# Optimization experiments

Measured on AMD Instinct MI355X. Metric: run time of the kernel, lower is better.

The kernel has to match this reference:

```python
import math
import jax, jax.numpy as jnp
from jax import lax
import numpy as np

D_MODEL = 2048
BATCH = 8
SEQ = 2048
DEPTH = 4
DEC_BATCH = 32
DEC_SEQ = 64
PAST_LEN = 1024

CHUNK = 64
D_MIX = D_MODEL
A_HEADS = 4
A_HEAD_DIM = 128
A_WIDTH = A_HEADS * A_HEAD_DIM
IDX_HEADS = 16
IDX_DIM = 64
DSA_TOPK = 256
B_HEADS = 4
B_HEAD_DIM = 128
B_WIDTH = B_HEADS * B_HEAD_DIM
B_PREV_CHUNKS = 8
B_WIN = B_PREV_CHUNKS * CHUNK
REL_CLIP = 128
C_WIDTH = D_MIX - A_WIDTH - B_WIDTH
C_HEAD_DIM = 64
C_HEADS = C_WIDTH // C_HEAD_DIM
C_GROUPS = 4
C_STATE = 128
CONV_W = 4
CONV_DIM = C_WIDTH + 2 * C_GROUPS * C_STATE
D_FF = 4 * D_MODEL
ROPE_THETA = 500000.0
EPS = 1e-5

_COLS = (A_WIDTH, A_WIDTH, A_WIDTH, IDX_HEADS * IDX_DIM, IDX_DIM, IDX_HEADS,
         B_WIDTH, B_WIDTH, B_WIDTH,
         C_WIDTH, CONV_DIM, C_HEADS)
SPLIT_OFFSETS = tuple(int(v) for v in np.cumsum(_COLS)[:-1])
IN_COLS = int(sum(_COLS))


def rms_norm(x, w):
    x32 = x.astype(jnp.float32)
    y = x32 * lax.rsqrt(jnp.mean(x32 * x32, axis=-1, keepdims=True) + EPS)
    return y.astype(x.dtype) * w


def partial_rope(x, pos):
    d = x.shape[-1]
    rot = d // 4
    half = rot // 2
    inv = ROPE_THETA ** (-jnp.arange(half, dtype=jnp.float32) * 2.0 / rot)
    ang = pos.astype(jnp.float32)[:, None] * inv[None, :]
    cos = jnp.cos(ang)[None, :, None, :]
    sin = jnp.sin(ang)[None, :, None, :]
    x32 = x.astype(jnp.float32)
    x1, x2 = x32[..., :half], x32[..., half:rot]
    out = jnp.concatenate([x1 * cos - x2 * sin, x2 * cos + x1 * sin, x32[..., rot:]], axis=-1)
    return out.astype(x.dtype)


def dsa_select_attend(q, qi, wi, k, v, ki, limit, topk):
    S = k.shape[1]
    d = q.shape[-1]
    idx_logits = jnp.einsum('bqhd,bsd->bqhs', qi, ki).astype(jnp.float32) * IDX_DIM ** -0.5
    score = jnp.einsum('bqhs,bqh->bqs', jax.nn.relu(idx_logits), wi.astype(jnp.float32))
    admissible = jnp.arange(S) < limit
    score = jnp.where(admissible[None, None, :], score, -jnp.inf)
    _, sel = lax.top_k(score, topk)
    valid = sel < limit
    kg = jax.vmap(lambda kk, ii: kk[ii])(k, sel)
    vg = jax.vmap(lambda vv, ii: vv[ii])(v, sel)
    logits = jnp.einsum('bqhd,bqkhd->bhqk', q, kg).astype(jnp.float32) * d ** -0.5
    logits = jnp.where(valid[:, None, :, :], logits, -jnp.inf)
    p = jax.nn.softmax(logits, axis=-1).astype(v.dtype)
    return jnp.einsum('bhqk,bqkhd->bqhd', p, vg)


def dsa_prompt(q, qi, wi, k, v, ki):
    b, t = q.shape[:2]
    nc = t // CHUNK
    topk = min(DSA_TOPK, t // 4)

    def one_chunk(c):
        s0 = c * CHUNK
        sl = lambda a: lax.dynamic_slice_in_dim(a, s0, CHUNK, axis=1)
        return dsa_select_attend(sl(q), sl(qi), sl(wi), k, v, ki, s0 + CHUNK, topk)

    o = lax.map(one_chunk, jnp.arange(nc))
    return jnp.moveaxis(o, 0, 1).reshape(b, t, A_HEADS, A_HEAD_DIM)


def dsa_sample(q, qi, wi, k, v, ki):
    L = k.shape[1]
    topk = min(DSA_TOPK, L // 4)

    def one_seq(a):
        return dsa_select_attend(*[z[None] for z in a], L, topk)[0]

    return lax.map(one_seq, (q, qi, wi, k, v, ki))


def rel_bias(table, rel):
    return table[:, jnp.clip(rel, -REL_CLIP, REL_CLIP) + REL_CLIP]


def band_attn_prompt(q, k, v, table):
    b, t, h, d = q.shape
    nc = t // CHUNK
    nb = B_PREV_CHUNKS + 1
    qc = q.reshape(b, nc, CHUNK, h, d)
    pad = ((0, 0), (B_WIN, 0), (0, 0), (0, 0))
    kc = jnp.pad(k, pad).reshape(b, nc + B_PREV_CHUNKS, CHUNK, h, d)
    vc = jnp.pad(v, pad).reshape(b, nc + B_PREV_CHUNKS, CHUNK, h, d)
    band_idx = jnp.arange(nc)[:, None] + jnp.arange(nb)[None, :]
    kb = kc[:, band_idx].reshape(b, nc, nb * CHUNK, h, d)
    vb = vc[:, band_idx].reshape(b, nc, nb * CHUNK, h, d)
    j = jnp.arange(nb * CHUNK)
    rel = (B_WIN + jnp.arange(CHUNK))[:, None] - j[None, :]
    valid = (jnp.arange(nc)[:, None] * CHUNK - B_WIN + j[None, :]) >= 0
    logits = jnp.einsum('bcqhd,bckhd->bchqk', qc, kb).astype(jnp.float32) * d ** -0.5
    logits = logits + rel_bias(table, rel).astype(jnp.float32)[None, None]
    logits = jnp.where(valid[None, :, None, None, :], logits, -jnp.inf)
    p = jax.nn.softmax(logits, axis=-1).astype(v.dtype)
    o = jnp.einsum('bchqk,bckhd->bcqhd', p, vb)
    return o.reshape(b, t, h, d)


def band_attn_sample(q, k_new, v_new, k_buf, v_buf, table):
    t = q.shape[1]
    d = q.shape[-1]
    nbuf = k_buf.shape[1]
    k = jnp.concatenate([k_buf, k_new], axis=1)
    v = jnp.concatenate([v_buf, v_new], axis=1)
    rel = (nbuf + jnp.arange(t))[:, None] - jnp.arange(nbuf + t)[None, :]
    logits = jnp.einsum('bqhd,bkhd->bhqk', q, k).astype(jnp.float32) * d ** -0.5
    logits = logits + rel_bias(table, rel).astype(jnp.float32)[None]
    p = jax.nn.softmax(logits, axis=-1).astype(v.dtype)
    return jnp.einsum('bhqk,bkhd->bqhd', p, v)


def causal_dwconv(x, buf, w, bias):
    t = x.shape[1]
    xp = jnp.concatenate([buf, x], axis=1)
    y = bias + xp[:, 0:t] * w[0]
    for j in range(1, CONV_W):
        y = y + xp[:, j:j + t] * w[j]
    return y, xp[:, -(CONV_W - 1):]


def segsum(a):
    T = a.shape[-1]
    cs = jnp.cumsum(a, axis=-1)
    seg = cs[..., :, None] - cs[..., None, :]
    mask = jnp.tril(jnp.ones((T, T), dtype=bool))
    return jnp.where(mask, seg, -jnp.inf)


def ssd_scan(x, dt, a, bm, cm, h0, block):
    b, L, H, P = x.shape
    nc = L // block
    xd = (x * dt[..., None]).reshape(b, nc, block, H, P)
    ad = (dt * a).reshape(b, nc, block, H).transpose(0, 3, 1, 2)
    bm = bm.reshape(b, nc, block, H, -1)
    cm = cm.reshape(b, nc, block, H, -1)
    a_cs = jnp.cumsum(ad, axis=-1)
    decay_in = jnp.exp(segsum(ad))
    cb = jnp.einsum('bclhn,bcshn->bhcls', cm, bm)
    y_diag = jnp.einsum('bhcls,bcshp->bclhp', cb * decay_in, xd)
    decay_to_end = jnp.exp(a_cs[..., -1:] - a_cs)
    chunk_states = jnp.einsum('bclhn,bhcl,bclhp->bchpn', bm, decay_to_end, xd)
    states = jnp.concatenate([h0[:, None], chunk_states], axis=1)
    chunk_decay = jnp.exp(segsum(jnp.pad(a_cs[..., -1], ((0, 0), (0, 0), (1, 0)))))
    states = jnp.einsum('bhzc,bchpn->bzhpn', chunk_decay, states)
    h_in, h_last = states[:, :-1], states[:, -1]
    y_off = jnp.einsum('bclhn,bchpn,bhcl->bclhp', cm, h_in, jnp.exp(a_cs))
    return (y_diag + y_off).reshape(b, L, H, P), h_last


def ssd_mixer(z, xbc, dt_raw, conv_buf, h0, conv_w, conv_b, dt_bias, a_log, d_skip, gate_norm, block):
    f32 = jnp.float32
    b, t = z.shape[:2]
    xbc_c, new_buf = causal_dwconv(xbc, conv_buf, conv_w, conv_b)
    xbc_c = jax.nn.silu(xbc_c)
    xs, bs, cs = jnp.split(xbc_c, [C_WIDTH, C_WIDTH + C_GROUPS * C_STATE], axis=-1)
    rep = C_HEADS // C_GROUPS
    xs = xs.reshape(b, t, C_HEADS, C_HEAD_DIM).astype(f32)
    bs = jnp.repeat(bs.reshape(b, t, C_GROUPS, C_STATE).astype(f32), rep, axis=2)
    cs = jnp.repeat(cs.reshape(b, t, C_GROUPS, C_STATE).astype(f32), rep, axis=2)
    dt = jax.nn.softplus(dt_raw.astype(f32) + dt_bias.astype(f32))
    a = -jnp.exp(a_log.astype(f32))
    y, h_last = ssd_scan(xs, dt, a, bs, cs, h0.astype(f32), block)
    y = (y + d_skip.astype(f32)[:, None] * xs).reshape(b, t, C_WIDTH)
    g = (y * jax.nn.silu(z.astype(f32))).reshape(b, t, C_GROUPS, C_WIDTH // C_GROUPS)
    g = g * lax.rsqrt(jnp.mean(g * g, axis=-1, keepdims=True) + EPS)
    out = g.reshape(b, t, C_WIDTH).astype(z.dtype) * gate_norm
    return out, h_last.astype(z.dtype), new_buf


def trunk_layer(x, pos, lw, past):
    (norm1, w_in, w_out, b_rel, conv_w, conv_b, dt_bias, a_log, d_skip, gate_norm,
     norm2, w_up, w_down) = lw
    b, t, _ = x.shape
    h = rms_norm(x, norm1)
    proj = jnp.einsum('btd,de->bte', h, w_in)
    aq, ak, av, iq, ik, iw, bq, bk, bv, cz, cxbc, cdt = jnp.split(proj, SPLIT_OFFSETS, axis=-1)
    aq = partial_rope(aq.reshape(b, t, A_HEADS, A_HEAD_DIM), pos)
    ak = partial_rope(ak.reshape(b, t, A_HEADS, A_HEAD_DIM), pos)
    av = av.reshape(b, t, A_HEADS, A_HEAD_DIM)
    iq = partial_rope(iq.reshape(b, t, IDX_HEADS, IDX_DIM), pos)
    ik = partial_rope(ik.reshape(b, t, 1, IDX_DIM), pos)[:, :, 0]
    iw = iw * IDX_HEADS ** -0.5
    bq = bq.reshape(b, t, B_HEADS, B_HEAD_DIM)
    bk = bk.reshape(b, t, B_HEADS, B_HEAD_DIM)
    bv = bv.reshape(b, t, B_HEADS, B_HEAD_DIM)
    if past is None:
        o_a = dsa_prompt(aq, iq, iw, ak, av, ik)
        o_b = band_attn_prompt(bq, bk, bv, b_rel)
        conv_buf = jnp.zeros((b, CONV_W - 1, CONV_DIM), x.dtype)
        h0 = jnp.zeros((b, C_HEADS, C_HEAD_DIM, C_STATE), jnp.float32)
        block = CHUNK
        nkeep = min(B_WIN, t)
        b_k_rows, b_v_rows = bk[:, t - nkeep:], bv[:, t - nkeep:]
    else:
        pk, pv, pki, pbk, pbv, ph, pconv = past
        o_a = dsa_sample(aq, iq, iw,
                         jnp.concatenate([pk, ak], axis=1),
                         jnp.concatenate([pv, av], axis=1),
                         jnp.concatenate([pki, ik], axis=1))
        o_b = band_attn_sample(bq, bk, bv, pbk, pbv, b_rel)
        conv_buf, h0, block = pconv, ph, t
        b_k_rows, b_v_rows = bk, bv
    o_c, h_last, conv_new = ssd_mixer(cz, cxbc, cdt, conv_buf, h0, conv_w, conv_b,
                                      dt_bias, a_log, d_skip, gate_norm, block)
    mix = jnp.concatenate([o_a.reshape(b, t, A_WIDTH), o_b.reshape(b, t, B_WIDTH), o_c], axis=-1)
    x = x + jnp.einsum('bte,ed->btd', mix, w_out)
    u = jax.nn.relu(jnp.einsum('btd,df->btf', rms_norm(x, norm2), w_up))
    x = x + jnp.einsum('btf,fd->btd', jnp.square(u), w_down)
    return x, (ak, av, ik, b_k_rows, b_v_rows, h_last, conv_new)


def stack_states(states):
    return [jnp.stack([s[i] for s in states], axis=0) for i in range(7)]


def setup_inputs(seed: int = 0) -> dict:
    key = jax.random.key(seed)
    ks = jax.random.split(key, 24)
    f32 = jnp.float32
# ... rest of the reference not shown
```

## Files before the change

kernel.hip:

```cpp
#include <hip/hip_runtime.h>
#include <cstdio>
#include <cstdint>
#include <cstddef>
namespace pg8 {
#define PG8_LAS __attribute__((address_space(3)))
typedef unsigned short bf16_t;
typedef short bf16x8 __attribute__((ext_vector_type(8)));
typedef float f32x4 __attribute__((ext_vector_type(4)));
typedef unsigned u32x4 __attribute__((ext_vector_type(4)));
constexpr int BM = 256, BK = 64, HALF = 128, HTB = HALF * BK * 2  , STAGE_BYTES = 8 * HTB, NXCD = 8, WGM = 8;

__host__ __device__ __forceinline__ int lds_byte(int r, int c) { const int st = (r >> 4) * 2 + (c >> 5), rr = r & 15, cc = c & 31, ob = rr * 64 + cc * 2; return st * 1024 + (ob ^ (((ob >> 9) & 1) << 5)); }
__host__ __device__ __forceinline__ void stage_rc(int b, int& R, int& C) { const int st = b / 1024, sb = b % 1024, swz = sb ^ (((sb >> 9) & 1) << 5); R = (st >> 1) * 16 + swz / 64; C = (st & 1) * 32 + (swz % 64) / 2; }
__host__ __device__ __forceinline__ int perm32(int rho) { const int n = rho >> 4, i = rho & 15; return 8 * (i >> 2) + 4 * n + (i & 3); }

struct Unit { int pm, pn, kq; };
struct Gemm { const bf16_t* A; const bf16_t* Bt; int M, N, K, ld; };

struct StaticOrder {
    int nM, nN, nwg, G, c;
    __host__ __device__ void init(int M, int N, int G_, int c_) { nM = M / BM; nN = N / BM; nwg = nM * nN; G = G_; c = c_; }
    __host__ __device__ bool next(int i, Unit& u) const {
        const long L = (long)i * G + c; if (L >= nwg) return false;
        int wgid = (int)L; { const int q = nwg / NXCD, r = nwg % NXCD, xcd = wgid % NXCD, off = wgid / NXCD; wgid = (xcd < r ? xcd * (q + 1) : r * (q + 1) + (xcd - r) * q) + off; }
// ... 193 lines not shown
                for (int m = 0; m < 4; ++m)
#pragma unroll
                    for (int n = 0; n < 2; ++n) acc[a][b][m][n] = (f32x4){0.f, 0.f, 0.f, 0.f};
        cur = nxt; cA = nA; cB = nB; ++ui;
        if constexpr (ALIGN_EPI) { if (wr == 1) PG8_BAR; }
    }
    PG8_WAIT_V(0);
    if constexpr (!ALIGN_EPI) { if (wr == 0) PG8_BAR; }
    PG8_BAR;
    if constexpr (Epi::AFTER_DRAIN) { E.fused(acc, cur, wr, wc, fr, fq, lds, wid, lane); S.done(cur); }
#undef PG8_SA
#undef PG8_SB
#undef PG8_STAGE
#undef PG8_LDA
#undef PG8_LDB
#undef PG8_MMA
#undef PG8_WAIT_V
#undef PG8_WAIT_L
#undef PG8_BAR
#undef PG8_SCHED
}
}

#define DI __device__ __forceinline__
#define LAS __attribute__((address_space(3)))
typedef unsigned short bf16;
typedef short bf16x8 __attribute__((ext_vector_type(8)));
typedef short s16x4 __attribute__((ext_vector_type(4)));
typedef short v4i16_t __attribute__((ext_vector_type(4)));
typedef float f32x4 __attribute__((ext_vector_type(4)));
typedef float f32x16 __attribute__((ext_vector_type(16)));
typedef unsigned u32x4 __attribute__((ext_vector_type(4)));
typedef unsigned u32x2 __attribute__((ext_vector_type(2)));

constexpr int DM = 2048, NB = 8, SEQ = 2048, DEPTH = 4, DBAT = 32, DSEQ = 64, PAST = 1024, BWIN = 512;
constexpr int NTP = NB * SEQ, NTS = DBAT * DSEQ, NTOK = NTP + NTS;
constexpr int INC = 7264, INP = 7424, DFF = 8192;
constexpr int C_AQ = 0, C_AK = 512, C_AV = 1024, C_IQ = 1536, C_IK = 2560, C_IW = 2624, C_BQ = 2640, C_BK = 3152, C_BV = 3664, C_CZ = 4176, C_XBC = 5200, C_DT = 7248;
constexpr float EPS = 1e-5f;
constexpr int NWAVES = 8, NTHR = 512;

constexpr size_t SZ_YP = (size_t)NTP * DM, SZ_YS = (size_t)NTS * DM;
constexpr size_t SZ_PAK = (size_t)DEPTH * NB * SEQ * 512, SZ_PKI = (size_t)DEPTH * NB * SEQ * 64, SZ_PBK = (size_t)DEPTH * NB * BWIN * 512;
constexpr size_t SZ_PSSM = (size_t)DEPTH * NB * 16 * 64 * 128, SZ_PCONV = (size_t)DEPTH * NB * 3 * 2048;
constexpr size_t SZ_SAK = (size_t)DEPTH * DBAT * DSEQ * 512, SZ_SKI = (size_t)DEPTH * DBAT * DSEQ * 64, SZ_SBK = SZ_SAK;
constexpr size_t SZ_SSSM = (size_t)DEPTH * DBAT * 16 * 64 * 128, SZ_SCONV = (size_t)DEPTH * DBAT * 3 * 2048;
constexpr size_t OFF_YP = 0, OFF_YS = OFF_YP + SZ_YP, OFF_P_AK = OFF_YS + SZ_YS, OFF_P_AV = OFF_P_AK + SZ_PAK, OFF_P_KI = OFF_P_AV + SZ_PAK,
                 OFF_P_BK = OFF_P_KI + SZ_PKI, OFF_P_BV = OFF_P_BK + SZ_PBK, OFF_P_SSM = OFF_P_BV + SZ_PBK, OFF_P_CONV = OFF_P_SSM + SZ_PSSM,
                 OFF_S_AK = OFF_P_CONV + SZ_PCONV, OFF_S_AV = OFF_S_AK + SZ_SAK, OFF_S_KI = OFF_S_AV + SZ_SAK, OFF_S_BK = OFF_S_KI + SZ_SKI,
                 OFF_S_BV = OFF_S_BK + SZ_SBK, OFF_S_SSM = OFF_S_BV + SZ_SBK, OFF_S_CONV = OFF_S_SSM + SZ_SSSM, OUT_TOTAL = OFF_S_CONV + SZ_SCONV;
static_assert(OUT_TOTAL == 165085184, "output size");

constexpr size_t MiB = 1u << 20;
constexpr size_t WS_CTL = 0, CTL_ZERO_BYTES = 1 * MiB;
constexpr size_t WS_ROPE = 1 * MiB;
constexpr size_t WS_W = 2 * MiB;
constexpr size_t W_IN_B = (size_t)INP * DM * 2, W_OUT_B = (size_t)DM * DM * 2, W_UP_B = (size_t)DFF * DM * 2, W_DN_B = (size_t)DM * DFF * 2, W_LAYER_B = W_IN_B + W_OUT_B + W_UP_B + W_DN_B;
static_assert(W_LAYER_B == 101 * MiB, "weights per layer");
constexpr size_t WS_X = WS_W + DEPTH * W_LAYER_B;
constexpr size_t WS_H = WS_X + (size_t)NTOK * DM * 4;
constexpr size_t WS_MIX = WS_H + (size_t)NTOK * DM * 2;
constexpr size_t WS_PU = WS_MIX + (size_t)NTOK * DM * 2;
constexpr size_t WS_XBC = WS_PU + (size_t)NTOK * DFF * 2;
constexpr size_t WS_G = WS_XBC + (size_t)NTOK * 2048 * 2;
constexpr size_t WS_DTS = WS_G + (size_t)NTOK * 1024 * 4;
constexpr size_t WS_CAK = WS_DTS + 2 * MiB;
// ... 153 lines not shown
        if (outf) ((f32x4*)outf)[lane + 64 * j] = o; }
}
DI void sincos_tab(float ang, float& c, float& s) {
    const double a = (double)ang; const double kq = rint(a * 0.63661977236758134308); const double x = a - kq * 1.57079632679489661923; const double x2 = x * x;
    const double sn = x * (1.0 + x2 * (-1.0 / 6 + x2 * (1.0 / 120 + x2 * (-1.0 / 5040 + x2 * (1.0 / 362880 + x2 * (-1.0 / 39916800 + x2 * (1.0 / 6227020800.0)))))));
    const double cn = 1.0 + x2 * (-0.5 + x2 * (1.0 / 24 + x2 * (-1.0 / 720 + x2 * (1.0 / 40320 + x2 * (-1.0 / 3628800 + x2 * (1.0 / 479001600 + x2 * (-1.0 / 87178291200.0)))))));
    const int q = ((int)kq) & 3;
    const double cc = (q == 0) ? cn : (q == 1) ? -sn : (q == 2) ? -cn : sn;
    const double sc = (q == 0) ? sn : (q == 1) ? cn : (q == 2) ? -sn : -cn;
    c = (float)cc; s = (float)sc;
}
DI void p0_prologue(const Ctx& C, const Args& A) {
    LAS float* scr = (LAS float*)(C.lds + C.wave * 16384);
    const int gw = C.bid * NWAVES + C.wave, NGW = C.G * NWAVES;
    constexpr int I_IN = (DM / 64) * (INC / 32), I_OUT = (DM / 64) * (DM / 32), I_UP = (DM / 64) * (DFF / 32), I_DN = (DFF / 64) * (DM / 32), I_L = I_IN + I_OUT + I_UP + I_DN;
    for (int it = gw; it < DEPTH * I_L; it += NGW) {
        const int l = it / I_L; int r = it % I_L;
        if (r < I_IN) { p0_transpose_item(A.in[10] + (size_t)l * DM * INC, DM, INC, w_in_t(C, l), scr, r, C.lane); continue; } r -= I_IN;
        if (r < I_OUT) { p0_transpose_item(A.in[11] + (size_t)l * DM * DM, DM, DM, w_out_t(C, l), scr, r, C.lane); continue; } r -= I_OUT;
        if (r < I_UP) { p0_transpose_item(A.in[20] + (size_t)l * DM * DFF, DM, DFF, w_up_t(C, l), scr, r, C.lane); continue; } r -= I_UP;
        p0_transpose_item(A.in[21] + (size_t)l * DFF * DM, DFF, DM, w_dn_t(C, l), scr, r, C.lane);
    }
    { const int gt = C.bid * NTHR + C.tid, NGT = C.G * NTHR; constexpr int CH_L = (INP - INC) * DM / 8;
      for (int i = gt; i < DEPTH * CH_L; i += NGT) { const int l = i / CH_L, c = i % CH_L; ((u32x4*)(w_in_t(C, l) + (size_t)INC * DM))[c] = (u32x4){0u, 0u, 0u, 0u}; }
      float* ra = ws_f(C, WS_ROPE); float* ri = ra + 2048 * 16 * 2;
      for (int i = gt; i < 2048 * 24; i += NGT) { const int pos = i / 24, k = i % 24; const bool isa = k < 16; const int fi = isa ? k : k - 16;
          const double ex = isa ? (double)fi / 16.0 : (double)fi / 8.0; const float inv = (float)exp2(-ex * 18.931568569324174  );
          const float ang = (float)pos * inv; float c, s; sincos_tab(ang, c, s);
          float* dst = isa ? ra + (pos * 16 + fi) * 2 : ri + (pos * 8 + fi) * 2; dst[0] = c; dst[1] = s; } }
    for (int m = gw; m < NTOK; m += NGW) { const float* src = m < NTP ? A.in[0] + (size_t)m * DM : A.in[1] + (size_t)(m - NTP) * DM;
        rms_row(src, ws_f(C, WS_X) + (size_t)m * DM, A.in[9], ws_bf(C, WS_H) + (size_t)m * DM, nullptr, C.lane); }
}

DI void cvt_store8(const bf16* src, float* dst) {
    const u32x4 v = *(const u32x4*)src; float f[8]; unpack8(v, f);
    ((f32x4*)dst)[0] = (f32x4){f[0], f[1], f[2], f[3]}; ((f32x4*)dst)[1] = (f32x4){f[4], f[5], f[6], f[7]};
}
DI void m0_row(const Ctx& C, const Args& A, int l, int r, int lane) {
    bf16* P = ws_bf(C, WS_PU) + (size_t)r * INP;
    const bool smp = r >= NTP; int b, t, pos;
    if (!smp) { b = r >> 11; t = r & 2047; pos = t; } else { const int rr = r - NTP; b = rr >> 6; t = rr & 63; pos = PAST + t; }
    float* out = C.out;
    float* o_ak = smp ? out + OFF_S_AK + ((size_t)(l * DBAT + b) * DSEQ + t) * 512 : out + OFF_P_AK + ((size_t)(l * NB + b) * SEQ + t) * 512;
    float* o_av = smp ? out + OFF_S_AV + ((size_t)(l * DBAT + b) * DSEQ + t) * 512 : out + OFF_P_AV + ((size_t)(l * NB + b) * SEQ + t) * 512;
    float* o_ki = smp ? out + OFF_S_KI + ((size_t)(l * DBAT + b) * DSEQ + t) * 64 : out + OFF_P_KI + ((size_t)(l * NB + b) * SEQ + t) * 64;
    const float* ropeA = ws_f(C, WS_ROPE) + (size_t)pos * 32; const float* ropeI = ws_f(C, WS_ROPE) + 2048 * 32 + (size_t)pos * 16;
    {
        const int i = lane & 15, c1 = (lane >> 4) * 128 + i, c2 = c1 + 16; const float cs = ropeA[2 * i], sn = ropeA[2 * i + 1];
        float x1 = bf2f(P[C_AQ + c1]), x2 = bf2f(P[C_AQ + c2]);
        P[C_AQ + c1] = f2bf(x1 * cs - x2 * sn); P[C_AQ + c2] = f2bf(x2 * cs + x1 * sn);
        x1 = bf2f(P[C_AK + c1]); x2 = bf2f(P[C_AK + c2]);
        const float y1 = x1 * cs - x2 * sn, y2 = x2 * cs + x1 * sn;
        P[C_AK + c1] = f2bf(y1); P[C_AK + c2] = f2bf(y2); o_ak[c1] = y1; o_ak[c2] = y2;
    }
    if (lane < 48) { const int col = (lane / 12) * 128 + 32 + (lane % 12) * 8; cvt_store8(P + C_AK + col, o_ak + col); }
    cvt_store8(P + C_AV + lane * 8, o_av + lane * 8);
#pragma unroll
    for (int k = 0; k < 2; ++k) {
        const int pid = lane + 64 * k, i = pid & 7, c1 = C_IQ + (pid >> 3) * 64 + i, c2 = c1 + 8; const float cs = ropeI[2 * i], sn = ropeI[2 * i + 1];
        const float x1 = bf2f(P[c1]), x2 = bf2f(P[c2]);
        P[c1] = f2bf(x1 * cs - x2 * sn); P[c2] = f2bf(x2 * cs + x1 * sn);
    }
    if (lane < 8) { const int i = lane; const float cs = ropeI[2 * i], sn = ropeI[2 * i + 1];
        const float x1 = bf2f(P[C_IK + i]), x2 = bf2f(P[C_IK + i + 8]); const float y1 = x1 * cs - x2 * sn, y2 = x2 * cs + x1 * sn;
        P[C_IK + i] = f2bf(y1); P[C_IK + i + 8] = f2bf(y2); o_ki[i] = y1; o_ki[i + 8] = y2;
    } else if (lane < 14) { const int col = 16 + (lane - 8) * 8; cvt_store8(P + C_IK + col, o_ki + col); }
    const bool keep = smp || t >= SEQ - BWIN;
    if (keep) {
        const size_t ro = smp ? ((size_t)(l * DBAT + b) * DSEQ + t) * 512 : ((size_t)(l * NB + b) * BWIN + (t - (SEQ - BWIN))) * 512;
        float* o_bk = out + (smp ? OFF_S_BK : OFF_P_BK) + ro; float* o_bv = out + (smp ? OFF_S_BV : OFF_P_BV) + ro;
        cvt_store8(P + C_BK + lane * 8, o_bk + lane * 8); cvt_store8(P + C_BV + lane * 8, o_bv + lane * 8);
    }
    if (lane < 16) { const float x = bf2f(P[C_DT + lane]) + A.in[15][l * 16 + lane];
        const float sp = x > 20.f ? x : log1pf(__expf(x)); ws_f(C, WS_DTS)[(size_t)r * 16 + lane] = sp; }
    const float* cw = A.in[13] + (size_t)l * 4 * 2048; const float* cb = A.in[14] + (size_t)l * 2048;
    const float* sconv = A.in[8] + (size_t)(l * DBAT + b) * 3 * 2048;
    bf16* xo = ws_bf(C, WS_XBC) + (size_t)r * 2048;
    const int stt = smp ? DSEQ - 3 : SEQ - 3;
    float* o_conv = (t >= stt) ? (smp ? out + OFF_S_CONV + ((size_t)(l * DBAT + b) * 3 + (t - stt)) * 2048 : out + OFF_P_CONV + ((size_t)(l * NB + b) * 3 + (t - stt)) * 2048) : nullptr;
#pragma unroll 1
    for (int it = 0; it < 4; ++it) {
        const int ch = (lane + 64 * it) * 8;
        float acc[8], x[8];
        { const f32x4 b0 = *(const f32x4*)(cb + ch), b1 = *(const f32x4*)(cb + ch + 4); acc[0] = b0.x; acc[1] = b0.y; acc[2] = b0.z; acc[3] = b0.w; acc[4] = b1.x; acc[5] = b1.y; acc[6] = b1.z; acc[7] = b1.w; }
#pragma unroll
        for (int j = 0; j < 4; ++j) {
            const int tt = t - 3 + j; bool have = true;
            if (tt >= 0) { unpack8(*(const u32x4*)(P + (ptrdiff_t)(j - 3) * INP + C_XBC + ch), x); }
            else if (smp) { const float* sp = sconv + (size_t)(3 + tt) * 2048 + ch; const f32x4 s0 = *(const f32x4*)sp, s1 = *(const f32x4*)(sp + 4);
                x[0] = s0.x; x[1] = s0.y; x[2] = s0.z; x[3] = s0.w; x[4] = s1.x; x[5] = s1.y; x[6] = s1.z; x[7] = s1.w; }
            else have = false;
            if (have) { const f32x4 w0 = *(const f32x4*)(cw + j * 2048 + ch), w1 = *(const f32x4*)(cw + j * 2048 + ch + 4);
                acc[0] += x[0] * w0.x; acc[1] += x[1] * w0.y; acc[2] += x[2] * w0.z; acc[3] += x[3] * w0.w; acc[4] += x[4] * w1.x; acc[5] += x[5] * w1.y; acc[6] += x[6] * w1.z; acc[7] += x[7] * w1.w; }
        }
        if (o_conv) { ((f32x4*)(o_conv + ch))[0] = (f32x4){x[0], x[1], x[2], x[3]}; ((f32x4*)(o_conv + ch))[1] = (f32x4){x[4], x[5], x[6], x[7]}; }
#pragma unroll
        for (int k = 0; k < 8; ++k) acc[k] = acc[k] / (1.f + __expf(-acc[k]));
        *(u32x4*)(xo + ch) = pack8(acc);
    }
}
DI void cvt_chunks(const float* src, bf16* dst, size_t nchunk, size_t gt, size_t ngt) {
    for (size_t i = gt; i < nchunk; i += ngt) { const f32x4 a = ((const f32x4*)src)[2 * i], b = ((const f32x4*)src)[2 * i + 1];
        u32x4 o; o.x = pk2(a.x, a.y); o.y = pk2(a.z, a.w); o.z = pk2(b.x, b.y); o.w = pk2(b.z, b.w); ((u32x4*)dst)[i] = o; }
}
DI void m0_phase(const Ctx& C, const Args& A, int l) {
    const int gw = C.bid * NWAVES + C.wave, NGW = C.G * NWAVES;
    for (int r = gw; r < NTOK; r += NGW) m0_row(C, A, l, r, C.lane);
    const size_t gt = (size_t)C.bid * NTHR + C.tid, ngt = (size_t)C.G * NTHR;
    cvt_chunks(A.in[2] + (size_t)l * DBAT * PAST * 512, ws_bf(C, WS_CAK), (size_t)DBAT * PAST * 512 / 8, gt, ngt);
    cvt_chunks(A.in[3] + (size_t)l * DBAT * PAST * 512, ws_bf(C, WS_CAV), (size_t)DBAT * PAST * 512 / 8, gt, ngt);
    cvt_chunks(A.in[4] + (size_t)l * DBAT * PAST * 64, ws_bf(C, WS_CKI), (size_t)DBAT * PAST * 64 / 8, gt, ngt);
    cvt_chunks(A.in[5] + (size_t)l * DBAT * BWIN * 512, ws_bf(C, WS_CBK), (size_t)DBAT * BWIN * 512 / 8, gt, ngt);
    cvt_chunks(A.in[6] + (size_t)l * DBAT * BWIN * 512, ws_bf(C, WS_CBV), (size_t)DBAT * BWIN * 512 / 8, gt, ngt);
}

struct KVSrc { const bf16* k0; const bf16* v0; int s0; int n0; const bf16* k1; const bf16* v1; int s1; };
template <int MODE>
DI void attn_unit(const Ctx& C, const bf16* Qp, int qstride, const KVSrc& S, int tile_lo, int tile_hi, bf16* Op, int ostride) {
    int tid = C.tid, lane = C.lane; asm volatile("" : "+v"(tid), "+v"(lane));
    const int w = C.wave, r = lane & 31, hh = lane >> 5;
    const int head = w >> 1, q = (w & 1) * 32 + r;
    LAS unsigned char* Vs = C.lds + ATT_V;
    bf16x8 qf[8];
    { const bf16* qrow = Qp + (size_t)q * qstride + head * 128 + 8 * hh;
#pragma unroll
      for (int ks = 0; ks < 8; ++ks) qf[ks] = *(const bf16x8*)(qrow + 16 * ks); }
    f32x16 o[4];
#pragma unroll
    for (int d = 0; d < 4; ++d)
#pragma unroll
        for (int i = 0; i < 16; ++i) o[d][i] = 0.f;
    float m = -1e30f, lsum = 0.f;
    constexpr float SC2 = 0.08838834764831845f * 1.4426950408889634f;
    constexpr float L2E = 1.4426950408889634f;
    bf16x8 kf[8]; u32x4 vr[4];
#define ATT_KLOAD(tile_) do { const int key_ = (tile_) * 32 + r; const bf16* kp_ = (key_ < S.n0 ? S.k0 + (ptrdiff_t)key_ * S.s0 : S.k1 + (ptrdiff_t)(key_ - S.n0) * S.s1) + head * 128 + 8 * hh; \
        _Pragma("unroll") for (int ks_ = 0; ks_ < 8; ++ks_) kf[ks_] = *(const bf16x8*)(kp_ + 16 * ks_); } while (0)
#define ATT_VLOAD(tile_) do { _Pragma("unroll") for (int i_ = 0; i_ < 4; ++i_) { const int ci_ = tid + 512 * i_, row_ = ci_ >> 6, ch_ = ci_ & 63, key_ = (tile_) * 32 + row_; \
        const bf16* vp_ = key_ < S.n0 ? S.v0 + (ptrdiff_t)key_ * S.s0 : S.v1 + (ptrdiff_t)(key_ - S.n0) * S.s1; vr[i_] = *(const u32x4*)(vp_ + ch_ * 8); } } while (0)
#define ATT_VSTORE(buf_) do { _Pragma("unroll") for (int i_ = 0; i_ < 4; ++i_) { const int ci_ = tid + 512 * i_, row_ = ci_ >> 6, ch_ = ci_ & 63; \
        *(LAS u32x4*)(Vs + (buf_) * (32 * VSTR) + row_ * VSTR + ch_ * 16) = vr[i_]; } } while (0)
    ATT_KLOAD(tile_lo); ATT_VLOAD(tile_lo);
    __syncthreads();
    ATT_VSTORE(0);
    if (tile_lo + 1 < tile_hi) ATT_VLOAD(tile_lo + 1);
    __syncthreads();
// ... 312 lines not shown
#define EN(k) (((PHASE_MASK) >> (k)) & 1)
constexpr int PH_PER_LAYER = 9, NPHASE = 1 + DEPTH * PH_PER_LAYER;
__global__ void __launch_bounds__(NTHR, 2) fwd(Args args) {
    extern __shared__ __attribute__((aligned(16))) unsigned char lds_raw[];
    Ctx C;
    C.lds = (LAS unsigned char*)lds_raw;
    C.tid = threadIdx.x; C.lane = C.tid & 63; C.wave = __builtin_amdgcn_readfirstlane(C.tid >> 6); C.G = gridDim.x; C.bid = blockIdx.x;
    C.ws = args.ws; C.out = args.out; C.ctl = (unsigned*)(args.ws + WS_CTL);
    const Args& A = args;
    for (int u = C.tid; u < (LDS_BYTES - LDSCTL_OFF) / 4; u += NTHR) ((LAS unsigned*)(C.lds + LDSCTL_OFF))[u] = 0u;
    __syncthreads();
    const int lo = args.ph_lo, hi = args.ph_hi;
    const bool multi = (hi - lo) > 1;
    XcdBarrier bar; bar.bar = C.ctl + CW_BAR; bar.x = 0; bar.st = (volatile LAS unsigned*)(C.lds + LDSCTL_OFF);
    if (multi) bar = xcd_barrier_post(C.ctl + CW_BAR, (volatile LAS unsigned*)(C.lds + LDSCTL_OFF));
#define IN(k) (lo <= (k) && (k) < hi)
#define FRESH() do { int t_ = threadIdx.x; asm volatile("" : "+v"(t_)); C.tid = t_; C.lane = t_ & 63; int w_ = __builtin_amdgcn_readfirstlane(t_ >> 6); asm volatile("" : "+s"(w_)); C.wave = w_; } while (0)
#define SEAM(k) do { if (IN((k) + 1)) xcd_barrier(bar); } while (0)

    if (EN(0) && IN(0)) { p0_prologue(C, A);
#if defined(PROBE_P02)
        __syncthreads(); p0_prologue(C, A);
#endif
        SEAM(0); }
#pragma unroll 1
    for (int l = 0; l < DEPTH; ++l) {
        const int pb = 1 + PH_PER_LAYER * l;
        if (EN(1) && IN(pb + 0)) { FRESH();
            pg8::Gemm g{ws_bf(C, WS_H), w_in_t(C, l), NTOK, INP, DM, DM}; pg8::StaticOrder S; S.init(NTOK, INP, C.G, C.bid);
            pg8::EpiBf16<0> E{ws_bf(C, WS_PU), INP};
            pg8::gemm_phase<pg8::EpiBf16<0>, pg8::StaticOrder, true, true>(C.lds, g, S, E);
            SEAM(pb + 0);
        }
        if (EN(2) && IN(pb + 1)) { FRESH(); m0_phase(C, A, l); SEAM(pb + 1); }
        if (IN(pb + 2)) { FRESH();
            unsigned* qh = C.ctl + CW_Q + 64 * (l * 4);
            if (EN(3)) for (;;) { const int u = q_next(C, qh); if (u >= NB * 16) break;
                ssd_unit(C, A, l, (u >> 4) * SEQ, SEQ / 64, u & 15, nullptr, C.out + OFF_P_SSM + ((size_t)(l * NB + (u >> 4)) * 16 + (u & 15)) * 8192); }
            if (EN(4)) for (;;) { const int u = q_next(C, qh + 64); if (u >= 288) break; dsa_unit(C, l, u); }
            if (EN(5)) for (;;) { const int u = q_next(C, qh + 128); if (u >= 288) break; band_unit(C, A, l, u); }
            if (EN(3)) for (;;) { const int u = q_next(C, qh + 192); if (u >= DBAT * 16) break;
                ssd_unit(C, A, l, NTP + (u >> 4) * DSEQ, 1, u & 15, A.in[7] + ((size_t)(l * DBAT + (u >> 4)) * 16 + (u & 15)) * 8192, C.out + OFF_S_SSM + ((size_t)(l * DBAT + (u >> 4)) * 16 + (u & 15)) * 8192); }
#if defined(PROBE_MIXK)
            { unsigned* qh2 = C.ctl + CW_Q + 64 * (16 + l * 4);
            if (PROBE_MIXK & 1) for (;;) { const int u = q_next(C, qh2); if (u >= NB * 16) break;
                ssd_unit(C, A, l, (u >> 4) * SEQ, SEQ / 64, u & 15, nullptr, C.out + OFF_P_SSM + ((size_t)(l * NB + (u >> 4)) * 16 + (u & 15)) * 8192); }
            if (PROBE_MIXK & 2) for (;;) { const int u = q_next(C, qh2 + 64); if (u >= 288) break; dsa_unit(C, l, u); }
            if (PROBE_MIXK & 4) for (;;) { const int u = q_next(C, qh2 + 128); if (u >= 288) break; band_unit(C, A, l, u); }
            if (PROBE_MIXK & 8) for (;;) { const int u = q_next(C, qh2 + 192); if (u >= DBAT * 16) break;
                ssd_unit(C, A, l, NTP + (u >> 4) * DSEQ, 1, u & 15, A.in[7] + ((size_t)(l * DBAT + (u >> 4)) * 16 + (u & 15)) * 8192, C.out + OFF_S_SSM + ((size_t)(l * DBAT + (u >> 4)) * 16 + (u & 15)) * 8192); } }
#endif
            SEAM(pb + 2);
        }
        if (EN(6) && IN(pb + 3)) { FRESH(); gate_norm_phase(C, A, l); SEAM(pb + 3); }
        if (EN(7) && IN(pb + 4)) { FRESH();
            { pg8::Gemm g{ws_bf(C, WS_MIX), w_out_t(C, l), NTP, DM, DM, DM}; pg8::StaticOrder S; S.init(NTP, DM, C.G, C.bid);
              pg8::EpiResF32 E{ws_f(C, WS_X), DM};
              pg8::gemm_phase<pg8::EpiResF32, pg8::StaticOrder, true, true>(C.lds, g, S, E); }
            __syncthreads();
            { pg8::Gemm g{ws_bf(C, WS_MIX), w_out_t(C, l), NTOK, DM, DM / 4, DM}; pg8::SplitOrder S; S.init(NTP / 256, NTS / 256, DM / 256, 4, C.G, C.bid);
              pg8::EpiSplitRes E{ws_f(C, WS_X), DM, ws_f(C, WS_G), (size_t)NTS * DM, NTP};
              pg8::gemm_phase<pg8::EpiSplitRes, pg8::SplitOrder, true, true>(C.lds, g, S, E); }
            SEAM(pb + 4);
        }
        if (EN(8) && IN(pb + 5)) { FRESH(); norm_phase(C, A.in[19] + (size_t)l * DM, ws_bf(C, WS_H), nullptr); SEAM(pb + 5); }
        if (EN(9) && IN(pb + 6)) { FRESH();
            pg8::Gemm g{ws_bf(C, WS_H), w_up_t(C, l), NTOK, DFF, DM, DM}; pg8::StaticOrder S; S.init(NTOK, DFF, C.G, C.bid);
// ... 55 lines not shown
```

Baseline: 10.61 ms.

## Restructure m0 phase with contiguous row ranges, sliding conv window and prefetch

Each wave now owns a contiguous range of rows instead of a strided set. It keeps a register sliding window of the previous three pre-conv xBC rows rather than reloading them per row, and prefetches the next row's data while processing the current one. Conv weights and biases are staged into LDS once per block, and the rope/copy accesses are vectorised into packed 32-bit loads. The cache fp32-to-bf16 conversion loop is unrolled with more loads in flight. This aims to cut redundant global loads and latency in the elementwise phase, at the cost of more register pressure and reliance on LDS not being in use during this phase.

```diff
diff --git a/kernel.hip b/kernel.hip
--- a/kernel.hip
+++ b/kernel.hip
@@ -249,6 +249,7 @@
 typedef float f32x16 __attribute__((ext_vector_type(16)));
 typedef unsigned u32x4 __attribute__((ext_vector_type(4)));
 typedef unsigned u32x2 __attribute__((ext_vector_type(2)));
+typedef float f32x2_t_ __attribute__((ext_vector_type(2)));
 
 constexpr int DM = 2048, NB = 8, SEQ = 2048, DEPTH = 4, DBAT = 32, DSEQ = 64, PAST = 1024, BWIN = 512;
 constexpr int NTP = NB * SEQ, NTS = DBAT * DSEQ, NTOK = NTP + NTS;
@@ -468,86 +469,117 @@
         rms_row(src, ws_f(C, WS_X) + (size_t)m * DM, A.in[9], ws_bf(C, WS_H) + (size_t)m * DM, nullptr, C.lane); }
 }
 
-DI void cvt_store8(const bf16* src, float* dst) {
-    const u32x4 v = *(const u32x4*)src; float f[8]; unpack8(v, f);
-    ((f32x4*)dst)[0] = (f32x4){f[0], f[1], f[2], f[3]}; ((f32x4*)dst)[1] = (f32x4){f[4], f[5], f[6], f[7]};
-}
-DI void m0_row(const Ctx& C, const Args& A, int l, int r, int lane) {
+struct M0Row { unsigned ra1, ra2, ri1, ri2, rk1, rk2; u32x4 cak, cav, cik, cbk, cbv, xb[4]; f32x4 tA, tI; bf16 dt; };
+DI void m0_decode(int r, bool& smp, int& b, int& t, int& pos) { smp = r >= NTP; if (!smp) { b = r >> 11; t = r & 2047; pos = t; } else { const int rr = r - NTP; b = rr >> 6; t = rr & 63; pos = PAST + t; } }
+DI void m0_load(const Ctx& C, int r, int lane, M0Row& R) {
+    const bf16* P = ws_bf(C, WS_PU) + (size_t)r * INP;
+    bool smp; int b, t, pos; m0_decode(r, smp, b, t, pos);
+    { const int h8 = lane >> 3, j = lane & 7; const bf16* p = P + (h8 < 4 ? C_AQ + h8 * 128 : C_AK + (h8 - 4) * 128) + 2 * j; R.ra1 = *(const unsigned*)p; R.ra2 = *(const unsigned*)(p + 16); }
+    { const int h16 = lane >> 2, j = lane & 3; const bf16* p = P + C_IQ + h16 * 64 + 2 * j; R.ri1 = *(const unsigned*)p; R.ri2 = *(const unsigned*)(p + 8); }
+    if (lane < 4) { const bf16* p = P + C_IK + 2 * lane; R.rk1 = *(const unsigned*)p; R.rk2 = *(const unsigned*)(p + 8); }
+    if (lane < 48) R.cak = *(const u32x4*)(P + C_AK + (lane / 12) * 128 + 32 + (lane % 12) * 8);
+    R.cav = *(const u32x4*)(P + C_AV + lane * 8);
+    if (lane >= 8 && lane < 14) R.cik = *(const u32x4*)(P + C_IK + 16 + (lane - 8) * 8);
+    if (smp || t >= SEQ - BWIN) { R.cbk = *(const u32x4*)(P + C_BK + lane * 8); R.cbv = *(const u32x4*)(P + C_BV + lane * 8); }
+    if (lane < 16) R.dt = P[C_DT + lane];
+#pragma unroll
+    for (int it = 0; it < 4; ++it) R.xb[it] = *(const u32x4*)(P + C_XBC + (lane + 64 * it) * 8);
+    R.tA = *(const f32x4*)(ws_f(C, WS_ROPE) + (size_t)pos * 32 + 4 * (lane & 7));
+    R.tI = *(const f32x4*)(ws_f(C, WS_ROPE) + 2048 * 32 + (size_t)pos * 16 + 4 * (lane & 3));
+}
+DI void rope2(unsigned a, unsigned bq, f32x4 t, float (&y1)[2], float (&y2)[2]) {
+    const float a0 = __uint_as_float(a << 16), a1 = __uint_as_float(a & 0xffff0000u), b0 = __uint_as_float(bq << 16), b1 = __uint_as_float(bq & 0xffff0000u);
+    y1[0] = a0 * t.x - b0 * t.y; y2[0] = b0 * t.x + a0 * t.y; y1[1] = a1 * t.z - b1 * t.w; y2[1] = b1 * t.z + a1 * t.w;
+}
+DI void st8f(float* dst, u32x4 v) { float f[8]; unpack8(v, f); ((f32x4*)dst)[0] = (f32x4){f[0], f[1], f[2], f[3]}; ((f32x4*)dst)[1] = (f32x4){f[4], f[5], f[6], f[7]}; }
+DI void m0_window(const Ctx& C, const Args& A, int l, int r, int lane, u32x4 (&wnd)[3][4]) {
+    bool smp; int b, t, pos; m0_decode(r, smp, b, t, pos);
+#pragma unroll
+    for (int k = 1; k <= 3; ++k) { const int tt = t - k;
+#pragma unroll
+        for (int it = 0; it < 4; ++it) { const int ch = (lane + 64 * it) * 8; u32x4 v = (u32x4){0u, 0u, 0u, 0u};
+            if (tt >= 0) v = *(const u32x4*)(ws_bf(C, WS_PU) + (size_t)(r - k) * INP + C_XBC + ch);
+            else if (smp) { const float* sp = A.in[8] + ((size_t)(l * DBAT + b) * 3 + (3 + tt)) * 2048 + ch; const f32x4 s0 = *(const f32x4*)sp, s1 = *(const f32x4*)(sp + 4);
+                v.x = pk2(s0.x, s0.y); v.y = pk2(s0.z, s0.w); v.z = pk2(s1.x, s1.y); v.w = pk2(s1.z, s1.w); }
+            wnd[3 - k][it] = v; } }
+}
+DI void m0_process(const Ctx& C, const Args& A, int l, int r, int lane, const M0Row& R, u32x4 (&wnd)[3][4], const LAS float* cwL, const LAS float* cbL) {
     bf16* P = ws_bf(C, WS_PU) + (size_t)r * INP;
-    const bool smp = r >= NTP; int b, t, pos;
-    if (!smp) { b = r >> 11; t = r & 2047; pos = t; } else { const int rr = r - NTP; b = rr >> 6; t = rr & 63; pos = PAST + t; }
+    bool smp; int b, t, pos; m0_decode(r, smp, b, t, pos);
     float* out = C.out;
     float* o_ak = smp ? out + OFF_S_AK + ((size_t)(l * DBAT + b) * DSEQ + t) * 512 : out + OFF_P_AK + ((size_t)(l * NB + b) * SEQ + t) * 512;
     float* o_av = smp ? out + OFF_S_AV + ((size_t)(l * DBAT + b) * DSEQ + t) * 512 : out + OFF_P_AV + ((size_t)(l * NB + b) * SEQ + t) * 512;
     float* o_ki = smp ? out + OFF_S_KI + ((size_t)(l * DBAT + b) * DSEQ + t) * 64 : out + OFF_P_KI + ((size_t)(l * NB + b) * SEQ + t) * 64;
-    const float* ropeA = ws_f(C, WS_ROPE) + (size_t)pos * 32; const float* ropeI = ws_f(C, WS_ROPE) + 2048 * 32 + (size_t)pos * 16;
-    {
-        const int i = lane & 15, c1 = (lane >> 4) * 128 + i, c2 = c1 + 16; const float cs = ropeA[2 * i], sn = ropeA[2 * i + 1];
-        float x1 = bf2f(P[C_AQ + c1]), x2 = bf2f(P[C_AQ + c2]);
-        P[C_AQ + c1] = f2bf(x1 * cs - x2 * sn); P[C_AQ + c2] = f2bf(x2 * cs + x1 * sn);
-        x1 = bf2f(P[C_AK + c1]); x2 = bf2f(P[C_AK + c2]);
-        const float y1 = x1 * cs - x2 * sn, y2 = x2 * cs + x1 * sn;
-        P[C_AK + c1] = f2bf(y1); P[C_AK + c2] = f2bf(y2); o_ak[c1] = y1; o_ak[c2] = y2;
-    }
-    if (lane < 48) { const int col = (lane / 12) * 128 + 32 + (lane % 12) * 8; cvt_store8(P + C_AK + col, o_ak + col); }
-    cvt_store8(P + C_AV + lane * 8, o_av + lane * 8);
-#pragma unroll
-    for (int k = 0; k < 2; ++k) {
-        const int pid = lane + 64 * k, i = pid & 7, c1 = C_IQ + (pid >> 3) * 64 + i, c2 = c1 + 8; const float cs = ropeI[2 * i], sn = ropeI[2 * i + 1];
-        const float x1 = bf2f(P[c1]), x2 = bf2f(P[c2]);
-        P[c1] = f2bf(x1 * cs - x2 * sn); P[c2] = f2bf(x2 * cs + x1 * sn);
-    }
-    if (lane < 8) { const int i = lane; const float cs = ropeI[2 * i], sn = ropeI[2 * i + 1];
-        const float x1 = bf2f(P[C_IK + i]), x2 = bf2f(P[C_IK + i + 8]); const float y1 = x1 * cs - x2 * sn, y2 = x2 * cs + x1 * sn;
-        P[C_IK + i] = f2bf(y1); P[C_IK + i + 8] = f2bf(y2); o_ki[i] = y1; o_ki[i + 8] = y2;
-    } else if (lane < 14) { const int col = 16 + (lane - 8) * 8; cvt_store8(P + C_IK + col, o_ki + col); }
-    const bool keep = smp || t >= SEQ - BWIN;
-    if (keep) {
+    float y1[2], y2[2];
+    { const int h8 = lane >> 3, j = lane & 7; rope2(R.ra1, R.ra2, R.tA, y1, y2);
+      bf16* p = P + (h8 < 4 ? C_AQ + h8 * 128 : C_AK + (h8 - 4) * 128) + 2 * j; *(unsigned*)p = pk2(y1[0], y1[1]); *(unsigned*)(p + 16) = pk2(y2[0], y2[1]);
+      if (h8 >= 4) { float* o = o_ak + (h8 - 4) * 128 + 2 * j; *(f32x2_t_*)o = (f32x2_t_){y1[0], y1[1]}; *(f32x2_t_*)(o + 16) = (f32x2_t_){y2[0], y2[1]}; } }
+    { const int h16 = lane >> 2, j = lane & 3; rope2(R.ri1, R.ri2, R.tI, y1, y2);
+      bf16* p = P + C_IQ + h16 * 64 + 2 * j; *(unsigned*)p = pk2(y1[0], y1[1]); *(unsigned*)(p + 8) = pk2(y2[0], y2[1]); }
+    if (lane < 4) { rope2(R.rk1, R.rk2, R.tI, y1, y2);
+      bf16* p = P + C_IK + 2 * lane; *(unsigned*)p = pk2(y1[0], y1[1]); *(unsigned*)(p + 8) = pk2(y2[0], y2[1]);
+      float* o = o_ki + 2 * lane; *(f32x2_t_*)o = (f32x2_t_){y1[0], y1[1]}; *(f32x2_t_*)(o + 8) = (f32x2_t_){y2[0], y2[1]}; }
+    if (lane < 48) st8f(o_ak + (lane / 12) * 128 + 32 + (lane % 12) * 8, R.cak);
+    st8f(o_av + lane * 8, R.cav);
+    if (lane >= 8 && lane < 14) st8f(o_ki + 16 + (lane - 8) * 8, R.cik);
+    if (smp || t >= SEQ - BWIN) {
         const size_t ro = smp ? ((size_t)(l * DBAT + b) * DSEQ + t) * 512 : ((size_t)(l * NB + b) * BWIN + (t - (SEQ - BWIN))) * 512;
-        float* o_bk = out + (smp ? OFF_S_BK : OFF_P_BK) + ro; float* o_bv = out + (smp ? OFF_S_BV : OFF_P_BV) + ro;
-        cvt_store8(P + C_BK + lane * 8, o_bk + lane * 8); cvt_store8(P + C_BV + lane * 8, o_bv + lane * 8);
-    }
-    if (lane < 16) { const float x = bf2f(P[C_DT + lane]) + A.in[15][l * 16 + lane];
-        const float sp = x > 20.f ? x : log1pf(__expf(x)); ws_f(C, WS_DTS)[(size_t)r * 16 + lane] = sp; }
-    const float* cw = A.in[13] + (size_t)l * 4 * 2048; const float* cb = A.in[14] + (size_t)l * 2048;
-    const float* sconv = A.in[8] + (size_t)(l * DBAT + b) * 3 * 2048;
-    bf16* xo = ws_bf(C, WS_XBC) + (size_t)r * 2048;
+        st8f(out + (smp ? OFF_S_BK : OFF_P_BK) + ro + lane * 8, R.cbk); st8f(out + (smp ? OFF_S_BV : OFF_P_BV) + ro + lane * 8, R.cbv);
+    }
+    if (lane < 16) { const float x = bf2f(R.dt) + A.in[15][l * 16 + lane]; ws_f(C, WS_DTS)[(size_t)r * 16 + lane] = x > 20.f ? x : log1pf(__expf(x)); }
     const int stt = smp ? DSEQ - 3 : SEQ - 3;
     float* o_conv = (t >= stt) ? (smp ? out + OFF_S_CONV + ((size_t)(l * DBAT + b) * 3 + (t - stt)) * 2048 : out + OFF_P_CONV + ((size_t)(l * NB + b) * 3 + (t - stt)) * 2048) : nullptr;
-#pragma unroll 1
-    for (int it = 0; it < 4; ++it) {
-        const int ch = (lane + 64 * it) * 8;
+    bf16* xo = ws_bf(C, WS_XBC) + (size_t)r * 2048;
+#pragma unroll
+    for (int it = 0; it < 4; ++it) { const int ch = (lane + 64 * it) * 8;
         float acc[8], x[8];
-        { const f32x4 b0 = *(const f32x4*)(cb + ch), b1 = *(const f32x4*)(cb + ch + 4); acc[0] = b0.x; acc[1] = b0.y; acc[2] = b0.z; acc[3] = b0.w; acc[4] = b1.x; acc[5] = b1.y; acc[6] = b1.z; acc[7] = b1.w; }
-#pragma unroll
-        for (int j = 0; j < 4; ++j) {
-            const int tt = t - 3 + j; bool have = true;
-            if (tt >= 0) { unpack8(*(const u32x4*)(P + (ptrdiff_t)(j - 3) * INP + C_XBC + ch), x); }
-            else if (smp) { const float* sp = sconv + (size_t)(3 + tt) * 2048 + ch; const f32x4 s0 = *(const f32x4*)sp, s1 = *(const f32x4*)(sp + 4);
-                x[0] = s0.x; x[1] = s0.y; x[2] = s0.z; x[3] = s0.w; x[4] = s1.x; x[5] = s1.y; x[6] = s1.z; x[7] = s1.w; }
-            else have = false;
-            if (have) { const f32x4 w0 = *(const f32x4*)(cw + j * 2048 + ch), w1 = *(const f32x4*)(cw + j * 2048 + ch + 4);
-                acc[0] += x[0] * w0.x; acc[1] += x[1] * w0.y; acc[2] += x[2] * w0.z; acc[3] += x[3] * w0.w; acc[4] += x[4] * w1.x; acc[5] += x[5] * w1.y; acc[6] += x[6] * w1.z; acc[7] += x[7] * w1.w; }
-        }
+        { const f32x4 b0 = *(const LAS f32x4*)(cbL + ch), b1 = *(const LAS f32x4*)(cbL + ch + 4); acc[0] = b0.x; acc[1] = b0.y; acc[2] = b0.z; acc[3] = b0.w; acc[4] = b1.x; acc[5] = b1.y; acc[6] = b1.z; acc[7] = b1.w; }
+#pragma unroll
+        for (int j = 0; j < 4; ++j) { unpack8(j < 3 ? wnd[j][it] : R.xb[it], x);
+            const f32x4 w0 = *(const LAS f32x4*)(cwL + j * 2048 + ch), w1 = *(const LAS f32x4*)(cwL + j * 2048 + ch + 4);
+            acc[0] += x[0] * w0.x; acc[1] += x[1] * w0.y; acc[2] += x[2] * w0.z; acc[3] += x[3] * w0.w; acc[4] += x[4] * w1.x; acc[5] += x[5] * w1.y; acc[6] += x[6] * w1.z; acc[7] += x[7] * w1.w; }
         if (o_conv) { ((f32x4*)(o_conv + ch))[0] = (f32x4){x[0], x[1], x[2], x[3]}; ((f32x4*)(o_conv + ch))[1] = (f32x4){x[4], x[5], x[6], x[7]}; }
 #pragma unroll
         for (int k = 0; k < 8; ++k) acc[k] = acc[k] / (1.f + __expf(-acc[k]));
         *(u32x4*)(xo + ch) = pack8(acc);
-    }
-}
-DI void cvt_chunks(const float* src, bf16* dst, size_t nchunk, size_t gt, size_t ngt) {
-    for (size_t i = gt; i < nchunk; i += ngt) { const f32x4 a = ((const f32x4*)src)[2 * i], b = ((const f32x4*)src)[2 * i + 1];
-        u32x4 o; o.x = pk2(a.x, a.y); o.y = pk2(a.z, a.w); o.z = pk2(b.x, b.y); o.w = pk2(b.z, b.w); ((u32x4*)dst)[i] = o; }
+        wnd[0][it] = wnd[1][it]; wnd[1][it] = wnd[2][it]; wnd[2][it] = R.xb[it];
+        asm volatile("" ::: "memory");
+    }
+}
+DI void cvt_f4(const float* src, bf16* dst, size_t n4, size_t gt, size_t ngt) {
+    size_t i = gt;
+    for (; i + 3 * ngt < n4; i += 4 * ngt) { f32x4 v[4];
+#pragma unroll
+        for (int k = 0; k < 4; ++k) v[k] = ((const f32x4*)src)[i + k * ngt];
+#pragma unroll
+        for (int k = 0; k < 4; ++k) { u32x2 o; o.x = pk2(v[k].x, v[k].y); o.y = pk2(v[k].z, v[k].w); ((u32x2*)dst)[i + k * ngt] = o; } }
+    for (; i < n4; i += ngt) { const f32x4 v = ((const f32x4*)src)[i]; u32x2 o; o.x = pk2(v.x, v.y); o.y = pk2(v.z, v.w); ((u32x2*)dst)[i] = o; }
 }
 DI void m0_phase(const Ctx& C, const Args& A, int l) {
-    const int gw = C.bid * NWAVES + C.wave, NGW = C.G * NWAVES;
-    for (int r = gw; r < NTOK; r += NGW) m0_row(C, A, l, r, C.lane);
+    LAS float* cwL = (LAS float*)C.lds; LAS float* cbL = cwL + 4 * 2048;
+    { const float* cw = A.in[13] + (size_t)l * 4 * 2048; const float* cb = A.in[14] + (size_t)l * 2048;
+      for (int i = C.tid; i < 2048; i += NTHR) ((LAS f32x4*)cwL)[i] = ((const f32x4*)cw)[i];
+      for (int i = C.tid; i < 512; i += NTHR) ((LAS f32x4*)cbL)[i] = ((const f32x4*)cb)[i]; }
+    __syncthreads();
+    const int gw = C.bid * NWAVES + C.wave, NGW = C.G * NWAVES, per = (NTOK + NGW - 1) / NGW;
+    const int r0 = gw * per, r1 = (r0 + per < NTOK) ? r0 + per : NTOK;
+    if (r0 < r1) {
+        u32x4 wnd[3][4]; M0Row cur, nxt;
+        m0_load(C, r0, C.lane, cur); m0_window(C, A, l, r0, C.lane, wnd);
+#pragma unroll 1
+        for (int r = r0; r < r1; ++r) {
+            if (r + 1 < r1) m0_load(C, r + 1, C.lane, nxt);
+            if (r != r0) { bool smp; int b, t, pos; m0_decode(r, smp, b, t, pos); if (t == 0) m0_window(C, A, l, r, C.lane, wnd); }
+            m0_process(C, A, l, r, C.lane, cur, wnd, cwL, cbL);
+            cur = nxt;
+        }
+    }
     const size_t gt = (size_t)C.bid * NTHR + C.tid, ngt = (size_t)C.G * NTHR;
-    cvt_chunks(A.in[2] + (size_t)l * DBAT * PAST * 512, ws_bf(C, WS_CAK), (size_t)DBAT * PAST * 512 / 8, gt, ngt);
-    cvt_chunks(A.in[3] + (size_t)l * DBAT * PAST * 512, ws_bf(C, WS_CAV), (size_t)DBAT * PAST * 512 / 8, gt, ngt);
-    cvt_chunks(A.in[4] + (size_t)l * DBAT * PAST * 64, ws_bf(C, WS_CKI), (size_t)DBAT * PAST * 64 / 8, gt, ngt);
-    cvt_chunks(A.in[5] + (size_t)l * DBAT * BWIN * 512, ws_bf(C, WS_CBK), (size_t)DBAT * BWIN * 512 / 8, gt, ngt);
-    cvt_chunks(A.in[6] + (size_t)l * DBAT * BWIN * 512, ws_bf(C, WS_CBV), (size_t)DBAT * BWIN * 512 / 8, gt, ngt);
+    cvt_f4(A.in[2] + (size_t)l * DBAT * PAST * 512, ws_bf(C, WS_CAK), (size_t)DBAT * PAST * 512 / 4, gt, ngt);
+    cvt_f4(A.in[3] + (size_t)l * DBAT * PAST * 512, ws_bf(C, WS_CAV), (size_t)DBAT * PAST * 512 / 4, gt, ngt);
+    cvt_f4(A.in[4] + (size_t)l * DBAT * PAST * 64, ws_bf(C, WS_CKI), (size_t)DBAT * PAST * 64 / 4, gt, ngt);
+    cvt_f4(A.in[5] + (size_t)l * DBAT * BWIN * 512, ws_bf(C, WS_CBK), (size_t)DBAT * BWIN * 512 / 4, gt, ngt);
+    cvt_f4(A.in[6] + (size_t)l * DBAT * BWIN * 512, ws_bf(C, WS_CBV), (size_t)DBAT * BWIN * 512 / 4, gt, ngt);
 }
 
 struct KVSrc { const bf16* k0; const bf16* v0; int s0; int n0; const bf16* k1; const bf16* v1; int s1; };
@@ -926,7 +958,8 @@
             pg8::gemm_phase<pg8::EpiBf16<0>, pg8::StaticOrder, true, true>(C.lds, g, S, E);
             SEAM(pb + 0);
         }
-        if (EN(2) && IN(pb + 1)) { FRESH(); m0_phase(C, A, l); SEAM(pb + 1); }
+        if (EN(2) && IN(pb + 1)) { FRESH();
+            m0_phase(C, A, l); SEAM(pb + 1); }
         if (IN(pb + 2)) { FRESH();
             unsigned* qh = C.ctl + CW_Q + 64 * (l * 4);
             if (EN(3)) for (;;) { const int u = q_next(C, qh); if (u >= NB * 16) break;
```

Measured after the change: 10.25 ms. -3.4%, faster.
